# Kernel tuning notes

Measured on AMD Instinct MI355X. Metric: run time of the kernel, lower is better.

The kernel has to match this reference:

```python
"""One inference step of a single-layer hybrid decoder trunk (parallel gated branches).

Each layer: u = RMSNorm(x); one combined input projection of u is split into
  - RG-LRU branch (width D_RNN): width-4 causal depthwise conv -> RG-LRU recurrence, times SiLU gate path
  - multi-scale causal pooling branch (width D_POOL, 4 channel groups, trailing windows 2/4/8/16):
    (trailing mean - token) -> per-group linear map -> per-channel scale, times SiLU gate path
  - memory cross-attention branch (4 heads x 256) into 256 memory tokens, times SiLU gate path
  - three per-channel merge gates (D_MODEL each).
Each branch is projected to D_MODEL by its row block of w_branch, the three are merged by
sigmoid gates, then one output projection w_out, then RMSNorm (sandwich post-norm), added to x.

Inputs:
  x_prompt (BATCH, SEQ, D_MODEL), x_sample (DEC_BATCH, DEC_SEQ, D_MODEL),
  mem_prompt (BATCH, N_MEM, D_MODEL),
  state_rglru_h (DEPTH, DEC_BATCH, D_RNN), state_conv (DEPTH, DEC_BATCH, CONV_W-1, D_RNN),
  state_pool (DEPTH, DEC_BATCH, POOL_HIST, D_POOL),
  cache_mem_k / cache_mem_v (DEPTH, DEC_BATCH, N_MEM, N_XHEADS, XHEAD_DIM), then weights.
Returns the tuple:
  (y_prompt (BATCH, SEQ, D_MODEL), y_sample (DEC_BATCH, DEC_SEQ, D_MODEL),
   new_h_prompt (DEPTH, BATCH, D_RNN), new_conv_prompt (DEPTH, BATCH, CONV_W-1, D_RNN),
   new_pool_prompt (DEPTH, BATCH, POOL_HIST, D_POOL),
   mem_k_prompt (DEPTH, BATCH, N_MEM, N_XHEADS, XHEAD_DIM), mem_v_prompt (same),
   new_h_sample (DEPTH, DEC_BATCH, D_RNN), new_conv_sample (DEPTH, DEC_BATCH, CONV_W-1, D_RNN),
   new_pool_sample (DEPTH, DEC_BATCH, POOL_HIST, D_POOL))
"""
import jax, jax.numpy as jnp
from jax import lax

D_MODEL = 2048
BATCH = 4
SEQ = 2048
DEPTH = 1
DEC_BATCH = 128
DEC_SEQ = 1
PAST_LEN = 16384

D_RNN = D_MODEL // 2
N_RNN_BLOCKS = 8
RNN_BLOCK = D_RNN // N_RNN_BLOCKS
CONV_W = 4
LRU_C = 8.0
D_POOL = D_MODEL // 2
POOL_WINDOWS = (2, 4, 8, 16)
N_POOL_GROUPS = len(POOL_WINDOWS)
POOL_GROUP = D_POOL // N_POOL_GROUPS
POOL_HIST = max(POOL_WINDOWS) - 1
N_MEM = 256
N_XHEADS = 4
XHEAD_DIM = D_MODEL // 8
D_X = N_XHEADS * XHEAD_DIM
N_BRANCH = 3
D_MIX = D_RNN + D_POOL + D_X
D_IN = 2 * D_MIX + N_BRANCH * D_MODEL
EPS = 1e-6


def rmsnorm(x, g):
    xf = x.astype(jnp.float32)
    y = xf * lax.rsqrt(jnp.mean(xf * xf, axis=-1, keepdims=True) + EPS)
    return (y * g.astype(jnp.float32)).astype(x.dtype)


def causal_conv(x, buf, w, b):
    L = x.shape[1]
    ext = jnp.concatenate([buf.astype(x.dtype), x], axis=1)
    out = b + sum(w[k] * ext[:, k:k + L] for k in range(CONV_W))
    return out, ext[:, -(CONV_W - 1):]


def rg_lru(x, h0, w_a, b_a, w_x, b_x, lam):
    B, L, _ = x.shape
    xb = x.reshape(B, L, N_RNN_BLOCKS, RNN_BLOCK)
    r = jax.nn.sigmoid((jnp.einsum('blnd,nde->blne', xb, w_a).reshape(B, L, D_RNN) + b_a).astype(jnp.float32))
    i = jax.nn.sigmoid((jnp.einsum('blnd,nde->blne', xb, w_x).reshape(B, L, D_RNN) + b_x).astype(jnp.float32))
    log_a = -LRU_C * r * jax.nn.softplus(-lam.astype(jnp.float32))
    a = jnp.exp(log_a)
    mult = jnp.sqrt(-jnp.expm1(2.0 * log_a))
    bterm = mult * i * x.astype(jnp.float32)
    bterm = bterm.at[:, 0].add(a[:, 0] * h0.astype(jnp.float32))

    def combine(lhs, rhs):
        a1, b1 = lhs
        a2, b2 = rhs
        return a1 * a2, a2 * b1 + b2

    _, h = lax.associative_scan(combine, (a, bterm), axis=1)
    return h.astype(x.dtype), h[:, -1].astype(x.dtype)


def pool_mix(x, hist, pos, w_pool, pool_scale):
    L = x.shape[1]
    ext = jnp.concatenate([hist.astype(jnp.float32), x.astype(jnp.float32)], axis=1)
    cs = jnp.concatenate([jnp.zeros_like(ext[:, :1]), jnp.cumsum(ext, axis=1)], axis=1)
    end = cs[:, POOL_HIST + 1:POOL_HIST + 1 + L]
    xf = x.astype(jnp.float32)
    outs = []
    for g, w in enumerate(POOL_WINDOWS):
        c0, c1 = g * POOL_GROUP, (g + 1) * POOL_GROUP
        start = cs[:, POOL_HIST + 1 - w:POOL_HIST + 1 - w + L, c0:c1]
        cnt = jnp.minimum(pos + 1, w).astype(jnp.float32)[None, :, None]
        d = (end[..., c0:c1] - start) / cnt - xf[..., c0:c1]
        outs.append(jnp.einsum('bld,de->ble', d, w_pool[g].astype(jnp.float32)))
    out = jnp.concatenate(outs, axis=-1) * pool_scale.astype(jnp.float32)
    return out.astype(x.dtype), ext[:, -POOL_HIST:].astype(x.dtype)


def mem_kv(mem, g_mem, w_kv):
    B, M, _ = mem.shape
    kv = rmsnorm(mem, g_mem) @ w_kv
    k, v = jnp.split(kv, 2, axis=-1)
    return k.reshape(B, M, N_XHEADS, XHEAD_DIM), v.reshape(B, M, N_XHEADS, XHEAD_DIM)


def cross_attn(q, k, v):
    B, L = q.shape[:2]
    s = jnp.einsum('blhd,bmhd->bhlm', q, k).astype(jnp.float32) * (XHEAD_DIM ** -0.5)
    p = jax.nn.softmax(s, axis=-1)
    o = jnp.einsum('bhlm,bmhd->blhd', p.astype(v.dtype), v)
    return o.reshape(B, L, D_X)


def layer(x, pos, conv_buf, h0, pool_hist, mem_k, mem_v, g_pre, w_in, conv_w, conv_b,
          w_rg_a, b_rg_a, w_rg_x, b_rg_x, lru_lambda, w_pool, pool_scale, w_branch, w_out, g_post):
    B, L, _ = x.shape
    u = rmsnorm(x, g_pre)
    z = u @ w_in
    cuts = [D_RNN, 2 * D_RNN, 2 * D_RNN + D_POOL, 2 * D_RNN + 2 * D_POOL,
            2 * D_RNN + 2 * D_POOL + D_X, 2 * D_MIX]
    xr, gr, xp, gp, q, gx, gates = jnp.split(z, cuts, axis=-1)
    xr_c, new_conv = causal_conv(xr, conv_buf, conv_w, conv_b)
    h, h_last = rg_lru(xr_c, h0, w_rg_a, b_rg_a, w_rg_x, b_rg_x, lru_lambda)
    o_r = h * jax.nn.silu(gr)
    o_p, new_hist = pool_mix(xp, pool_hist, pos, w_pool, pool_scale)
    o_p = o_p * jax.nn.silu(gp)
    o_x = cross_attn(q.reshape(B, L, N_XHEADS, XHEAD_DIM), mem_k, mem_v) * jax.nn.silu(gx)
    y_r = o_r @ w_branch[:D_RNN]
    y_p = o_p @ w_branch[D_RNN:D_RNN + D_POOL]
    y_x = o_x @ w_branch[D_RNN + D_POOL:]
    gs = jax.nn.sigmoid(gates.astype(jnp.float32)).reshape(B, L, N_BRANCH, D_MODEL).astype(x.dtype)
    merged = gs[:, :, 0] * y_r + gs[:, :, 1] * y_p + gs[:, :, 2] * y_x
    out = merged @ w_out
    return x + rmsnorm(out, g_post), new_conv, h_last, new_hist


def setup_inputs(seed: int = 0) -> dict:
    key = jax.random.key(seed)
    ks = jax.random.split(key, 32)
    f32 = jnp.float32

    def nrm(k, shape, scale):
        return jax.random.normal(k, shape, f32) * scale

    a0 = jax.random.uniform(ks[12], (DEPTH, D_RNN), f32, 0.9, 0.999) ** (1.0 / LRU_C)
    return {
        'x_prompt': nrm(ks[0], (BATCH, SEQ, D_MODEL), 1.0),
        'x_sample': nrm(ks[1], (DEC_BATCH, DEC_SEQ, D_MODEL), 1.0),
        'mem_prompt': nrm(ks[2], (BATCH, N_MEM, D_MODEL), 1.0),
        'state_rglru_h': nrm(ks[3], (DEPTH, DEC_BATCH, D_RNN), 0.5),
        'state_conv': nrm(ks[4], (DEPTH, DEC_BATCH, CONV_W - 1, D_RNN), 1.0),
        'state_pool': nrm(ks[5], (DEPTH, DEC_BATCH, POOL_HIST, D_POOL), 1.0),
        'cache_mem_k': nrm(ks[6], (DEPTH, DEC_BATCH, N_MEM, N_XHEADS, XHEAD_DIM), 1.0),
        'cache_mem_v': nrm(ks[7], (DEPTH, DEC_BATCH, N_MEM, N_XHEADS, XHEAD_DIM), 1.0),
        'g_pre': 1.0 + nrm(ks[8], (DEPTH, D_MODEL), 0.05),
        'w_in': nrm(ks[9], (DEPTH, D_MODEL, D_IN), D_MODEL ** -0.5),
        'conv_w': nrm(ks[10], (DEPTH, CONV_W, D_RNN), CONV_W ** -0.5),
        'conv_b': nrm(ks[11], (DEPTH, D_RNN), 0.02),
        'w_rg_a': nrm(ks[13], (DEPTH, N_RNN_BLOCKS, RNN_BLOCK, RNN_BLOCK), RNN_BLOCK ** -0.5),
        'b_rg_a': nrm(ks[14], (DEPTH, D_RNN), 0.02),
        'w_rg_x': nrm(ks[15], (DEPTH, N_RNN_BLOCKS, RNN_BLOCK, RNN_BLOCK), RNN_BLOCK ** -0.5),
        'b_rg_x': nrm(ks[16], (DEPTH, D_RNN), 0.02),
        'lru_lambda': jnp.log(a0) - jnp.log1p(-a0),
        'w_pool': nrm(ks[17], (DEPTH, N_POOL_GROUPS, POOL_GROUP, POOL_GROUP), POOL_GROUP ** -0.5),
        'pool_scale': 1.0 + nrm(ks[18], (DEPTH, D_POOL), 0.05),
        'g_mem': 1.0 + nrm(ks[19], (DEPTH, D_MODEL), 0.05),
        'w_kv': nrm(ks[20], (DEPTH, D_MODEL, 2 * D_X), D_MODEL ** -0.5),
        'w_branch': nrm(ks[21], (DEPTH, D_MIX, D_MODEL), (D_MIX // N_BRANCH) ** -0.5),
        'w_out': nrm(ks[22], (DEPTH, D_MODEL, D_MODEL), D_MODEL ** -0.5),
        'g_post': 1.0 + nrm(ks[23], (DEPTH, D_MODEL), 0.05),
    }


def reference(x_prompt, x_sample, mem_prompt, state_rglru_h, state_conv, state_pool,
              cache_mem_k, cache_mem_v, g_pre, w_in, conv_w, conv_b, w_rg_a, b_rg_a,
              w_rg_x, b_rg_x, lru_lambda, w_pool, pool_scale, g_mem, w_kv, w_branch,
              w_out, g_post):
    B, S, _ = x_prompt.shape
    pos_p = jnp.arange(S, dtype=jnp.int32)
    pos_s = PAST_LEN + jnp.arange(x_sample.shape[1], dtype=jnp.int32)
    yp, ys = x_prompt, x_sample
    hp_l, cp_l, pp_l, mk_l, mv_l, hs_l, cs_l, ps_l = [], [], [], [], [], [], [], []
    for l in range(DEPTH):
        lw = (g_pre[l], w_in[l], conv_w[l], conv_b[l], w_rg_a[l], b_rg_a[l], w_rg_x[l],
              b_rg_x[l], lru_lambda[l], w_pool[l], pool_scale[l], w_branch[l], w_out[l], g_post[l])
        mk, mv = mem_kv(mem_prompt, g_mem[l], w_kv[l])
        zc = jnp.zeros((B, CONV_W - 1, D_RNN), yp.dtype)
        zh = jnp.zeros((B, D_RNN), yp.dtype)
        zp = jnp.zeros((B, POOL_HIST, D_POOL), yp.dtype)
        yp, c_p, h_p, p_p = layer(yp, pos_p, zc, zh, zp, mk, mv, *lw)
        ys, c_s, h_s, p_s = layer(ys, pos_s, state_conv[l], state_rglru_h[l], state_pool[l],
                                  cache_mem_k[l], cache_mem_v[l], *lw)
        hp_l.append(h_p); cp_l.append(c_p); pp_l.append(p_p); mk_l.append(mk); mv_l.append(mv)
        hs_l.append(h_s); cs_l.append(c_s); ps_l.append(p_s)
    new_h_prompt = jnp.stack(hp_l)
    new_conv_prompt = jnp.stack(cp_l)
    new_pool_prompt = jnp.stack(pp_l)
    mem_k_prompt = jnp.stack(mk_l)
    mem_v_prompt = jnp.stack(mv_l)
    new_h_sample = jnp.stack(hs_l)
    new_conv_sample = jnp.stack(cs_l)
    new_pool_sample = jnp.stack(ps_l)
    return (yp, ys, new_h_prompt, new_conv_prompt, new_pool_prompt, mem_k_prompt, mem_v_prompt,
            new_h_sample, new_conv_sample, new_pool_sample)
```

## Files before the change

kernel.hip:

```cpp
#include <hip/hip_runtime.h>
#include <hip/hip_cooperative_groups.h>
#include <cstdio>
#include <cstdint>
namespace cg = cooperative_groups;

#define LAS __attribute__((address_space(3)))
typedef unsigned short bf16_t;
typedef short bf16x8 __attribute__((ext_vector_type(8)));
typedef short bf16x4 __attribute__((ext_vector_type(4)));
typedef float f32x4 __attribute__((ext_vector_type(4)));
typedef float f32x2 __attribute__((ext_vector_type(2)));
typedef unsigned u32x4 __attribute__((ext_vector_type(4)));
typedef unsigned u32x2 __attribute__((ext_vector_type(2)));

#ifndef MK_N_LAUNCHES
#define MK_N_LAUNCHES 1
#endif
#ifndef CG_SEAM_MASK
#define CG_SEAM_MASK 0
#endif
#define USE_CG_SEAM(k) (((CG_SEAM_MASK) >> (k)) & 1)
#ifndef PROBE_REPEAT
#define PROBE_REPEAT -1
#endif
// ... 253 lines not shown
    __syncthreads();
    if (tid == 0) {
        (void)__hip_atomic_fetch_add(cnt, 1u, __ATOMIC_RELAXED, __HIP_MEMORY_SCOPE_AGENT);
        unsigned spins = 0;
        while (__hip_atomic_load(cnt, __ATOMIC_RELAXED, __HIP_MEMORY_SCOPE_AGENT) < (unsigned)NSL) { __builtin_amdgcn_s_sleep(2); if (++spins > (1u << 21)) break; }
        __builtin_amdgcn_fence(__ATOMIC_ACQUIRE, "agent"); asm volatile("s_waitcnt vmcnt(0)" ::: "memory");
    }
    __syncthreads();
    unsigned mask = 0;
    if (NSL >= 1 && ks == 0) mask = share_body<NSL, HALF, 0>(acc, slabs, tid);
    if (NSL >= 2 && ks == 1) mask = share_body<NSL, HALF, (NSL >= 2 ? 1 : 0)>(acc, slabs, tid);
    if (NSL >= 3 && ks == 2) mask = share_body<NSL, HALF, (NSL >= 3 ? 2 : 0)>(acc, slabs, tid);
    if (NSL >= 4 && ks == 3) mask = share_body<NSL, HALF, (NSL >= 4 ? 3 : 0)>(acc, slabs, tid);
    if (NSL >= 5 && ks == 4) mask = share_body<NSL, HALF, (NSL >= 5 ? 4 : 0)>(acc, slabs, tid);
    if (NSL >= 6 && ks == 5) mask = share_body<NSL, HALF, (NSL >= 6 ? 5 : 0)>(acc, slabs, tid);
    return mask;
}

__device__ __forceinline__ void publish_count(unsigned* ctr) {
    asm volatile("s_waitcnt vmcnt(0)" ::: "memory"); __syncthreads();
    if (threadIdx.x == 0) { __builtin_amdgcn_fence(__ATOMIC_RELEASE, "agent"); asm volatile("s_waitcnt vmcnt(0)" ::: "memory"); __hip_atomic_fetch_add(ctr, 1u, __ATOMIC_RELAXED, __HIP_MEMORY_SCOPE_AGENT); }
}
__device__ __forceinline__ void publish_count_wt(unsigned* ctr) {
    asm volatile("s_waitcnt vmcnt(0)" ::: "memory"); __syncthreads();
    if (threadIdx.x == 0) __hip_atomic_fetch_add(ctr, 1u, __ATOMIC_RELAXED, __HIP_MEMORY_SCOPE_AGENT);
}
__device__ __forceinline__ void poll_count(unsigned* ctr, unsigned need) {
    unsigned spins = 0;
    while (__hip_atomic_load(ctr, __ATOMIC_RELAXED, __HIP_MEMORY_SCOPE_AGENT) < need) { __builtin_amdgcn_s_sleep(4); if (++spins > (1u << 21)) break; }
    __builtin_amdgcn_fence(__ATOMIC_ACQUIRE, "agent"); asm volatile("s_waitcnt vmcnt(0)" ::: "memory");
}

struct SchedP1 {
    int mode; int G, c; pg8::TileOrder to; const char* U; const char* WinT; const char* MEMN; const char* WkvT;
    __device__ __forceinline__ void a_ready(const pg8::Unit&) const {}
    __device__ __forceinline__ bool next(int i, pg8::Unit& u) const {
        const int L = i * G + c;
        int e;
        if (mode == 1) e = L;
        else { if (L < 32 * 48) { int pm, pn; to.map(L, pm, pn); u.A = U + (size_t)pm * 256 * 2048 * 2; u.B = WinT + (size_t)pn * 256 * 2048 * 2; u.pm = pm; u.pn = pn; u.kind = 0; u.nt = 32; u.half = 0; u.ks = 0; u.grp = 0; return true; }
            if (mode == 0) return false;
            e = L - 32 * 48; }
        if (e >= 80) return false;
        u.nt = 32; u.ks = 0; u.grp = 0;
        if (e < 32) { const int pm = e & 3, pn = e >> 2;
            u.A = MEMN + (size_t)pm * 256 * 2048 * 2; u.B = WkvT + (size_t)pn * 256 * 2048 * 2; u.pm = pm; u.pn = pn; u.kind = 2; u.half = 0; }
        else { const int t = e - 32;
            u.A = U + (size_t)32 * 256 * 2048 * 2; u.B = WinT + (size_t)t * 256 * 2048 * 2; u.pm = 32; u.pn = t; u.kind = 1; u.half = 1; }
        return true;
    }
};
template <bool EXTRA>
struct EpiP1T {
    bf16_t* Z; float* out; bf16_t* KB; bf16_t* VT; float* slabs; unsigned* cnt; volatile LAS unsigned* misc; unsigned* done; LAS unsigned char* ldsx;
    __device__ __forceinline__ void publish(int which) const {
        asm volatile("s_waitcnt vmcnt(0)" ::: "memory"); __syncthreads();
        if (threadIdx.x == 0) __hip_atomic_fetch_add(done + 64 * which, 1u, __ATOMIC_RELAXED, __HIP_MEMORY_SCOPE_AGENT);
    }
    __device__ __forceinline__ void operator()(f32x4 (&acc)[2][2][4][2], const pg8::Unit& u, int wr, int wc, int fr, int fq) const {
        const int row0 = u.pm * 256 + wr * 64 + fr, col0 = u.pn * 256 + wc * 32 + 8 * fq;
        unsigned cm = 0xffffu;

        if (!EXTRA || u.kind != 2) {
            const int seg = u.pn >> 2;
            const int act = (seg >= 6) ? 2 : ((seg & 1) ? 1 : 0);
#pragma unroll
            for (int ai = 0; ai < 2; ++ai) { if (ai == 1 && u.half) break;
#pragma unroll
                for (int m = 0; m < 4; ++m) { bf16_t* rowp = Z + (size_t)(row0 + ai * 128 + m * 16) * DIN + col0;
#pragma unroll
                    for (int bj = 0; bj < 2; ++bj) { if (EXTRA && !((cm >> ((ai * 2 + bj) * 4 + m)) & 1u)) continue;
                        f32x4 v0 = acc[ai][bj][m][0], v1 = acc[ai][bj][m][1];
                        if (act == 1) {
#pragma unroll
                            for (int j = 0; j < 4; ++j) { v0[j] = silu_f(v0[j]); v1[j] = silu_f(v1[j]); } }
                        else if (act == 2) {
#pragma unroll
                            for (int j = 0; j < 4; ++j) { v0[j] = sigmoid_f(v0[j]); v1[j] = sigmoid_f(v1[j]); } }
                        u32x4 w; w.x = cvt_pk_bf16(v0[0], v0[1]); w.y = cvt_pk_bf16(v0[2], v0[3]); w.z = cvt_pk_bf16(v1[0], v1[1]); w.w = cvt_pk_bf16(v1[2], v1[3]);
                        if (!EXTRA) __builtin_nontemporal_store(w, (u32x4*)(rowp + bj * 128));
                        else __builtin_amdgcn_raw_buffer_store_b128(w, __builtin_amdgcn_make_buffer_rsrc((void*)Z, (short)0, (int)((size_t)MPAD * DIN * 2), 0x00020000), (unsigned)((row0 + ai * 128 + m * 16) * DIN + col0 + bj * 128) * 2u, 0, 16); } } }
            if (EXTRA) publish(1);
        } else {
            const bool isV = u.pn >= 4;
            const int c0 = isV ? col0 - 1024 : col0;
            float* ob = out + (isV ? OFF_MEMV : OFF_MEMK);
            const __amdgpu_buffer_rsrc_t kvrs = __builtin_amdgcn_make_buffer_rsrc((void*)(isV ? VT : KB), (short)0, 1024 * 1024 * 2, 0x00020000);
#pragma unroll
            for (int ai = 0; ai < 2; ++ai)
#pragma unroll
                for (int m = 0; m < 4; ++m) { const int row = row0 + ai * 128 + m * 16;
#pragma unroll
                    for (int bj = 0; bj < 2; ++bj) { if (!((cm >> ((ai * 2 + bj) * 4 + m)) & 1u)) continue;
                        const f32x4 v0 = acc[ai][bj][m][0], v1 = acc[ai][bj][m][1]; const int col = c0 + bj * 128;
                        __builtin_nontemporal_store(v0, (f32x4*)(ob + (size_t)row * 1024 + col)); __builtin_nontemporal_store(v1, (f32x4*)(ob + (size_t)row * 1024 + col + 4));
                        u32x4 w; w.x = cvt_pk_bf16(v0[0], v0[1]); w.y = cvt_pk_bf16(v0[2], v0[3]); w.z = cvt_pk_bf16(v1[0], v1[1]); w.w = cvt_pk_bf16(v1[2], v1[3]);
                        if (!isV) __builtin_amdgcn_raw_buffer_store_b128(w, kvrs, (unsigned)(row * 1024 + col) * 2u, 0, 16);
                        else {
                            LAS unsigned char* pc = ldsx + 131072 + (threadIdx.x >> 6) * 1024;
                            *(LAS u32x4*)(pc + fr * 64 + fq * 16) = w;
                            asm volatile("s_waitcnt lgkmcnt(0)" ::: "memory");
                            const int lane = threadIdx.x & 63, tc = lane >> 1, th = lane & 1;
                            const LAS bf16_t* rp = (const LAS bf16_t*)(pc + (8 * th) * 64 + tc * 2);
                            u32x4 t; t.x = (unsigned)rp[0 * 32] | ((unsigned)rp[1 * 32] << 16); t.y = (unsigned)rp[2 * 32] | ((unsigned)rp[3 * 32] << 16);
                            t.z = (unsigned)rp[4 * 32] | ((unsigned)rp[5 * 32] << 16); t.w = (unsigned)rp[6 * 32] | ((unsigned)rp[7 * 32] << 16);
                            const int colb = (u.pn - 4) * 256 + wc * 32 + bj * 128, rowb = u.pm * 256 + wr * 64 + ai * 128 + m * 16;
                            __builtin_amdgcn_raw_buffer_store_b128(t, kvrs, (unsigned)((colb + tc) * 1024 + rowb + 8 * th) * 2u, 0, 16);
                            asm volatile("s_waitcnt lgkmcnt(0)" ::: "memory"); } } }
            publish(0);
        }
    }
};
__device__ __forceinline__ void wait_done(unsigned* done) {
    if (threadIdx.x == 0) { unsigned spins = 0;
        while (__hip_atomic_load(done, __ATOMIC_RELAXED, __HIP_MEMORY_SCOPE_AGENT) < 32u || __hip_atomic_load(done + 64, __ATOMIC_RELAXED, __HIP_MEMORY_SCOPE_AGENT) < 48u) { __builtin_amdgcn_s_sleep(8); if (++spins > (1u << 21)) break; }
        __builtin_amdgcn_fence(__ATOMIC_ACQUIRE, "agent"); asm volatile("s_waitcnt vmcnt(0)" ::: "memory"); }
    __syncthreads();
}
struct SchedP3 {
    int G, c; pg8::TileOrder to; const char* OALL; const char* WbT;
    __device__ __forceinline__ void a_ready(const pg8::Unit&) const {}
    __device__ __forceinline__ bool next(int i, pg8::Unit& u) const {
        const int nmine = (32 * 8 - c + G - 1) / G;
        if (i < 3 * nmine) { const int ti = i / 3, j = i - 3 * ti; const int L = ti * G + c;
            int pm, pn; to.map(L, pm, pn);
            u.A = OALL + ((size_t)pm * 256 * DMIX + (size_t)j * 1024) * 2; u.B = WbT + ((size_t)pn * 256 * DMIX + (size_t)j * 1024) * 2; u.pm = pm; u.pn = pn; u.kind = 0; u.aux = j; u.nt = 16; u.half = 0; u.ks = 0; u.grp = 0; return true; }
        const int e = (i - 3 * nmine) * G + c;
        if (e >= 48) return false;
        const int pn = e / 6, r = e - 6 * pn, j = r >> 1, k2 = r & 1;
        u.A = OALL + ((size_t)32 * 256 * DMIX + (size_t)j * 1024 + (size_t)k2 * 512) * 2; u.B = WbT + ((size_t)pn * 256 * DMIX + (size_t)j * 1024 + (size_t)k2 * 512) * 2;
        u.pm = 32; u.pn = pn; u.kind = 1; u.aux = j; u.nt = 8; u.half = 1; u.ks = r; u.grp = pn; return true;
    }
};
struct EpiP3 {
    const bf16_t* Z; bf16_t* PART; bf16_t* MERGED; float* slabs; unsigned* cnt; volatile LAS unsigned* misc; unsigned* done3;
    __device__ __forceinline__ void operator()(f32x4 (&acc)[2][2][4][2], const pg8::Unit& u, int wr, int wc, int fr, int fq) const {
        const int row0 = u.pm * 256 + wr * 64 + fr, col0 = u.pn * 256 + wc * 32 + 8 * fq, j = u.aux;
        if (u.kind == 0) {
            const __amdgpu_buffer_rsrc_t mrs = __builtin_amdgcn_make_buffer_rsrc((void*)MERGED, (short)0, (int)((size_t)MPAD * DM * 2), 0x00020000);
#pragma unroll
            for (int ai = 0; ai < 2; ++ai)
#pragma unroll
                for (int m = 0; m < 4; ++m) { const size_t row = (size_t)(row0 + ai * 128 + m * 16);
#pragma unroll
                    for (int bj = 0; bj < 2; ++bj) { const int col = col0 + bj * 128;
                        const u32x4 g = __builtin_nontemporal_load((const u32x4*)(Z + row * DIN + ZC_GT + j * DM + col));
                        f32x4 p0 = (f32x4){0.f, 0.f, 0.f, 0.f}, p1 = p0;
                        if (j > 0) { const u32x4 pp = *(const u32x4*)(PART + row * DM + col); p0 = (f32x4){bf_lo(pp.x), bf_hi(pp.x), bf_lo(pp.y), bf_hi(pp.y)}; p1 = (f32x4){bf_lo(pp.z), bf_hi(pp.z), bf_lo(pp.w), bf_hi(pp.w)}; }
                        const f32x4 a0 = acc[ai][bj][m][0], a1 = acc[ai][bj][m][1];
                        p0[0] += bf_lo(g.x) * a0[0]; p0[1] += bf_hi(g.x) * a0[1]; p0[2] += bf_lo(g.y) * a0[2]; p0[3] += bf_hi(g.y) * a0[3];
                        p1[0] += bf_lo(g.z) * a1[0]; p1[1] += bf_hi(g.z) * a1[1]; p1[2] += bf_lo(g.w) * a1[2]; p1[3] += bf_hi(g.w) * a1[3];
                        u32x4 w; w.x = cvt_pk_bf16(p0[0], p0[1]); w.y = cvt_pk_bf16(p0[2], p0[3]); w.z = cvt_pk_bf16(p1[0], p1[1]); w.w = cvt_pk_bf16(p1[2], p1[3]);
                        if (j < 2) *(u32x4*)(PART + row * DM + col) = w;
                        else __builtin_amdgcn_raw_buffer_store_b128(w, mrs, (unsigned)(row * DM + col) * 2u, 0, 16); } }
            if (j == 2) publish_count_wt(done3 + 64 * u.pm);
        } else {
#pragma unroll
            for (int m = 0; m < 4; ++m) { const size_t row = (size_t)(row0 + m * 16);
#pragma unroll
                for (int bj = 0; bj < 2; ++bj) { const int col = col0 + bj * 128;
                    const u32x4 g = __builtin_nontemporal_load((const u32x4*)(Z + row * DIN + ZC_GT + j * DM + col));
                    f32x4& a0 = acc[0][bj][m][0]; f32x4& a1 = acc[0][bj][m][1];
                    a0[0] *= bf_lo(g.x); a0[1] *= bf_hi(g.x); a0[2] *= bf_lo(g.y); a0[3] *= bf_hi(g.y);
                    a1[0] *= bf_lo(g.z); a1[1] *= bf_hi(g.z); a1[2] *= bf_lo(g.w); a1[3] *= bf_hi(g.w); } }
            const __amdgpu_buffer_rsrc_t mrs2 = __builtin_amdgcn_make_buffer_rsrc((void*)MERGED, (short)0, (int)((size_t)MPAD * DM * 2), 0x00020000);
            const unsigned cm = splitk_share<6, true>(acc, slabs + (size_t)u.grp * 6 * SLAB_FLOATS, u.ks, cnt + 64 * u.grp, misc);
#pragma unroll
            for (int m = 0; m < 4; ++m) { const size_t row = (size_t)(row0 + m * 16);
#pragma unroll
                for (int bj = 0; bj < 2; ++bj) { if (!((cm >> (bj * 4 + m)) & 1u)) continue;
                    const int col = col0 + bj * 128; const f32x4 p0 = acc[0][bj][m][0], p1 = acc[0][bj][m][1];
                    u32x4 w; w.x = cvt_pk_bf16(p0[0], p0[1]); w.y = cvt_pk_bf16(p0[2], p0[3]); w.z = cvt_pk_bf16(p1[0], p1[1]); w.w = cvt_pk_bf16(p1[2], p1[3]);
                    __builtin_amdgcn_raw_buffer_store_b128(w, mrs2, (unsigned)(row * DM + col) * 2u, 0, 16); } }
            publish_count_wt(done3 + 64 * 32);
        }
    }
};
struct SchedP4 {
    int G, c; pg8::TileOrder to; const char* MERGED; const char* WoT; unsigned* done3;
    __device__ __forceinline__ bool next(int i, pg8::Unit& u) const {
        const int L = i * G + c;
        if (L < 32 * 8) { int pm, pn; to.map(L, pm, pn);
            u.A = MERGED + (size_t)pm * 256 * DM * 2; u.B = WoT + (size_t)pn * 256 * DM * 2; u.pm = pm; u.pn = pn; u.kind = 0; u.aux = 0; u.nt = 32; u.half = 0; u.ks = 0; u.grp = 0; return true; }
        const int e = L - 32 * 8 - 48;
        if (e < 0 || e >= 32) return false;
        const int pn = e >> 2, ks = e & 3;
        u.A = MERGED + ((size_t)32 * 256 * DM + (size_t)ks * 512) * 2; u.B = WoT + ((size_t)pn * 256 * DM + (size_t)ks * 512) * 2; u.pm = 32; u.pn = pn; u.kind = 1; u.aux = 0; u.nt = 8; u.half = 1; u.ks = ks; u.grp = pn; return true;
    }
    __device__ __forceinline__ void a_ready(const pg8::Unit& n) const {
        if (threadIdx.x == 0) poll_count(done3 + 64 * n.pm, n.kind == 0 ? 8u : 48u);
        asm volatile("" ::: "memory"); __builtin_amdgcn_s_barrier(); asm volatile("" ::: "memory");
    }
};
struct EpiP4 {
    bf16_t* OUTF; float* slabs; unsigned* cnt; volatile LAS unsigned* misc; unsigned* done4;
    __device__ __forceinline__ void operator()(f32x4 (&acc)[2][2][4][2], const pg8::Unit& u, int wr, int wc, int fr, int fq) const {
        const int row0 = u.pm * 256 + wr * 64 + fr, col0 = u.pn * 256 + wc * 32 + 8 * fq;
        const __amdgpu_buffer_rsrc_t ors = __builtin_amdgcn_make_buffer_rsrc((void*)OUTF, (short)0, (int)((size_t)MPAD * DM * 2), 0x00020000);
        unsigned cm = 0xffffu;
        if (u.kind != 0) cm = splitk_share<4, true>(acc, slabs + (size_t)u.grp * 4 * SLAB_FLOATS, u.ks, cnt + 64 * u.grp, misc);
#pragma unroll
        for (int ai = 0; ai < 2; ++ai) { if (ai == 1 && u.half) break;
#pragma unroll
            for (int m = 0; m < 4; ++m) { const unsigned ooff = (unsigned)((row0 + ai * 128 + m * 16) * DM + col0) * 2u;
#pragma unroll
                for (int bj = 0; bj < 2; ++bj) { if (!((cm >> ((ai * 2 + bj) * 4 + m)) & 1u)) continue;
                    const f32x4 v0 = acc[ai][bj][m][0], v1 = acc[ai][bj][m][1];
                    u32x4 w; w.x = cvt_pk_bf16(v0[0], v0[1]); w.y = cvt_pk_bf16(v0[2], v0[3]); w.z = cvt_pk_bf16(v1[0], v1[1]); w.w = cvt_pk_bf16(v1[2], v1[3]);
                    __builtin_amdgcn_raw_buffer_store_b128(w, ors, ooff, bj * 256, 16); } } }
        publish_count_wt(done4 + 64 * u.pm);
    }
};

__device__ __forceinline__ void p0_transpose_item(const float* W, int N, bf16_t* WT, int ldt, LAS float* scr, int kb, int nb, int lane) {
    const int k0 = 64 * kb, n0 = 64 * nb;
    f32x4 v[16];
#pragma unroll
    for (int i = 0; i < 16; ++i) { const int idx = lane + 64 * i; v[i] = __builtin_nontemporal_load((const f32x4*)(W + (size_t)(k0 + (idx >> 4)) * N + n0 + 4 * (idx & 15))); }
#pragma unroll
    for (int i = 0; i < 16; ++i) { const int idx = lane + 64 * i, kr = idx >> 4; *(LAS f32x4*)(scr + kr * 68 + ((4 * (idx & 15)) ^ (((kr >> 3) & 3) << 3))) = v[i]; }
    asm volatile("s_waitcnt lgkmcnt(0)" ::: "memory");
    const int c = lane & 7;
#pragma unroll
    for (int j = 0; j < 8; ++j) { const int n = (lane >> 3) + 8 * j; const LAS float* s = scr + (8 * c) * 68 + (n ^ ((c & 3) << 3));
        u32x4 o; o.x = pk2(s[0 * 68], s[1 * 68]); o.y = pk2(s[2 * 68], s[3 * 68]); o.z = pk2(s[4 * 68], s[5 * 68]); o.w = pk2(s[6 * 68], s[7 * 68]);
        *(u32x4*)(WT + (size_t)(n0 + n) * ldt + k0 + 8 * c) = o; }
    asm volatile("s_waitcnt lgkmcnt(0)" ::: "memory");
}
__device__ __forceinline__ void rms_row_to_bf16(const float* xrow, const float* g, bf16_t* orow, int lane) {
    const f32x4* xr = (const f32x4*)xrow + lane; const f32x4* gr = (const f32x4*)g + lane;
    f32x4 v[8]; float s = 0.f;
#pragma unroll
    for (int j = 0; j < 8; ++j) { v[j] = __builtin_nontemporal_load(xr + 64 * j); s += (v[j].x * v[j].x + v[j].y * v[j].y) + (v[j].z * v[j].z + v[j].w * v[j].w); }
    const float rs = 1.0f / sqrtf(wave_sum(s) * (1.0f / DM) + EPS);
    u32x2* o8 = (u32x2*)orow + lane;
#pragma unroll
    for (int j = 0; j < 8; ++j) { const f32x4 gg = gr[64 * j]; u32x2 w; w.x = pk2(v[j].x * rs * gg.x, v[j].y * rs * gg.y); w.y = pk2(v[j].z * rs * gg.z, v[j].w * rs * gg.w); o8[64 * j] = w; }
// ... 372 lines not shown
#pragma unroll
          for (int k = 0; k < 4; ++k) PS[lane + 64 * k] = v[k] * inv; } }
    __syncthreads();
    { f32x4 a = (f32x4){0.f, 0.f, 0.f, 0.f};
#pragma unroll
      for (int i = 0; i < 32; ++i) { const float p = PS[32 * wid + i]; a += v4[i] * p; }
      *(LAS f32x4*)(PO + wid * 256 + 4 * lane) = a; }
    __syncthreads();
    if (tid < 256) { float o = 0.f;
#pragma unroll
        for (int w = 0; w < 8; ++w) o += PO[w * 256 + tid];
        const float gx = bf2f(Z[(size_t)(MP + s) * DIN + ZC_GX + h * 256 + tid]);
        OALL[(size_t)(MP + s) * DMIX + 2048 + h * 256 + tid] = (bf16_t)f2bf(o * gx); }
}

__device__ __forceinline__ void p5_rows(const Params& P, int m0, int mstep, int mend, int lane) {
    const bf16_t* OUTB = (const bf16_t*)(P.ws + WS_OUTB);
    for (int m = m0; m < mend; m += mstep) {
        const u32x4* orow = (const u32x4*)(OUTB + (size_t)m * DM) + lane;
        const f32x4* xrow = (const f32x4*)(m < MP ? P.x_prompt + (size_t)m * DM : P.x_sample + (size_t)(m - MP) * DM) + 2 * lane;
        const f32x4* gr = (const f32x4*)P.g_post + 2 * lane;
        u32x4 v[4]; f32x4 xa[4], xb[4]; float s = 0.f;
#pragma unroll
        for (int j = 0; j < 4; ++j) { v[j] = orow[64 * j]; xa[j] = xrow[128 * j]; xb[j] = xrow[128 * j + 1]; }
#pragma unroll
        for (int j = 0; j < 4; ++j) { const float a0 = bf_lo(v[j].x), a1 = bf_hi(v[j].x), a2 = bf_lo(v[j].y), a3 = bf_hi(v[j].y), a4 = bf_lo(v[j].z), a5 = bf_hi(v[j].z), a6 = bf_lo(v[j].w), a7 = bf_hi(v[j].w);
            s += ((a0 * a0 + a1 * a1) + (a2 * a2 + a3 * a3)) + ((a4 * a4 + a5 * a5) + (a6 * a6 + a7 * a7)); }
        const float rs = 1.0f / sqrtf(wave_sum(s) * (1.0f / DM) + EPS);
        f32x4* yrow = (f32x4*)(P.out + OFF_Y + (size_t)m * DM) + 2 * lane;
#pragma unroll
        for (int j = 0; j < 4; ++j) { const f32x4 g0 = gr[128 * j], g1 = gr[128 * j + 1];
            const f32x4 o0 = (f32x4){bf_lo(v[j].x), bf_hi(v[j].x), bf_lo(v[j].y), bf_hi(v[j].y)}, o1 = (f32x4){bf_lo(v[j].z), bf_hi(v[j].z), bf_lo(v[j].w), bf_hi(v[j].w)};
            yrow[128 * j] = xa[j] + o0 * rs * g0; yrow[128 * j + 1] = xb[j] + o1 * rs * g1; }
    }
}

__global__ void __launch_bounds__(512, 2) fwd_kernel(Params P) {
    extern __shared__ __attribute__((aligned(16))) unsigned char lds_raw[];
    LAS unsigned char* lds = (LAS unsigned char*)lds_raw;
    cg::grid_group grid = cg::this_grid();
    const int tid = threadIdx.x, lane = tid & 63, wave = __builtin_amdgcn_readfirstlane(tid >> 6);
    const int G = gridDim.x;
    const int lo = P.ph_lo, hi = P.ph_hi;
    volatile LAS unsigned* MISC = (volatile LAS unsigned*)(lds + LDS_MISC_OFF);
    if (tid < 16) MISC[tid] = 0u;
    __syncthreads();
    const XcdBarrier xbar = xcd_barrier_post((unsigned*)(P.ws + WS_CTL), MISC);
#define GSYNC(k) do { if (USE_CG_SEAM(k)) grid.sync(); else xcd_barrier(xbar); } while (0)
#define IN(k) (lo <= (k) && (k) < hi)
#define BOTH(k) (IN(k) && IN((k) + 1))
    if (IN(0)) { if (PROBE_REPEAT == 0) { p0_prologue(P, lds, G, wave, lane); GSYNC(9); } p0_prologue(P, lds, G, wave, lane); if (BOTH(0)) GSYNC(0); }
    if (IN(1)) {
        SchedP1 S; S.mode = 0; S.G = G; S.c = blockIdx.x; S.to.init(32, 48); S.U = (const char*)(P.ws + WS_U); S.WinT = (const char*)(P.ws + WS_WINT); S.MEMN = (const char*)(P.ws + WS_MEMN); S.WkvT = (const char*)(P.ws + WS_WKVT);
        EpiP1T<false> E; E.Z = (bf16_t*)(P.ws + WS_Z); E.out = P.out; E.KB = (bf16_t*)(P.ws + WS_KB); E.VT = (bf16_t*)(P.ws + WS_VT); E.slabs = (float*)(P.ws + WS_OALL); E.cnt = (unsigned*)(P.ws + WS_CTL) + CW_CNT + 64 * CNT_P1S; E.misc = MISC; E.done = (unsigned*)(P.ws + WS_CTL) + CW_DONE; E.ldsx = lds;
        if (PROBE_REPEAT == 1) { pg8::gemm_phase<EpiP1T<false>, SchedP1>(lds, 2048, 2048, S, E); GSYNC(9); }
        pg8::gemm_phase<EpiP1T<false>, SchedP1>(lds, 2048, 2048, S, E);
        if (BOTH(1)) GSYNC(9);
    }
    if (IN(2)) {
        constexpr int U_RGP = 256, U_RGS = 32, U_ATT = 256, U_PP = 256, U_PS = 32, U_SA = 512;
        constexpr int NU = U_RGP + U_RGS + U_ATT + U_PP + U_PS + U_SA;
        unsigned* done = (unsigned*)(P.ws + WS_CTL) + CW_DONE;
        { SchedP1 S; S.mode = 1; S.G = G; S.c = blockIdx.x; S.to.init(32, 48); S.U = (const char*)(P.ws + WS_U); S.WinT = (const char*)(P.ws + WS_WINT); S.MEMN = (const char*)(P.ws + WS_MEMN); S.WkvT = (const char*)(P.ws + WS_WKVT);
          EpiP1T<true> E; E.Z = (bf16_t*)(P.ws + WS_Z); E.out = P.out; E.KB = (bf16_t*)(P.ws + WS_KB); E.VT = (bf16_t*)(P.ws + WS_VT); E.slabs = (float*)(P.ws + WS_PART); E.cnt = (unsigned*)(P.ws + WS_CTL) + CW_CNT + 64 * CNT_P1S; E.misc = MISC; E.done = done; E.ldsx = lds;
          pg8::gemm_phase<EpiP1T<true>, SchedP1>(lds, 2048, 2048, S, E); }
        if (G == 256) {
            const int c = blockIdx.x;
            deferred_prep(P, lds, G, wave, lane);
            pool_unit<false>(P, lds, c >> 6, (c >> 4) & 3, c & 15);
            rglru_unit<false>(P, lds, c >> 6, (c >> 3) & 7, c & 7);
            wait_done(done);
            attn_unit(P, lds, c >> 6, (c >> 4) & 3, c & 15);
            {
              const int s0 = c < 80 ? c : (c < 160 ? 80 + 3 * (c - 80) : 320 + 2 * (c - 160)), ns = c < 80 ? 1 : (c < 160 ? 3 : 2);
              for (int k = 0; k < ns; ++k) sattn_unit(P, lds, (s0 + k) >> 2, (s0 + k) & 3); }
            if (c >= 224) rglru_unit<true>(P, lds, 0, (c - 224) >> 2, (c - 224) & 3);
            else if (c >= 192) pool_unit<true>(P, lds, 0, (c - 192) >> 3, (c - 192) & 7);
        } else {
        deferred_prep(P, lds, G, wave, lane);
        wait_done(done);
        for (int u = blockIdx.x; u < NU; u += G) {
            int r = u;
            if (r < U_RGP) { rglru_unit<false>(P, lds, r >> 6, (r >> 3) & 7, r & 7); continue; } r -= U_RGP;
            if (r < U_RGS) { rglru_unit<true>(P, lds, 0, r >> 2, r & 3); continue; } r -= U_RGS;
            if (r < U_ATT) { attn_unit(P, lds, r >> 6, (r >> 4) & 3, r & 15); continue; } r -= U_ATT;
            if (r < U_PP) { pool_unit<false>(P, lds, r >> 6, (r >> 4) & 3, r & 15); continue; } r -= U_PP;
            if (r < U_PS) { pool_unit<true>(P, lds, 0, r >> 3, r & 7); continue; } r -= U_PS;
            sattn_unit(P, lds, r >> 2, r & 3);
        }
        }
        __syncthreads();
        if (BOTH(2)) GSYNC(9);
    }
    if (IN(3)) {
        SchedP3 S; S.G = G; S.c = blockIdx.x; S.to.init(32, 8); S.OALL = (const char*)(P.ws + WS_OALL); S.WbT = (const char*)(P.ws + WS_WBT);
        EpiP3 E; E.Z = (const bf16_t*)(P.ws + WS_Z); E.PART = (bf16_t*)(P.ws + WS_PART); E.MERGED = (bf16_t*)(P.ws + WS_MERGED); E.slabs = (float*)(P.ws + WS_U); E.cnt = (unsigned*)(P.ws + WS_CTL) + CW_CNT + 64 * CNT_P3S; E.misc = MISC; E.done3 = (unsigned*)(P.ws + WS_CTL) + CW_DONE + 128;
        pg8::gemm_phase<EpiP3, SchedP3>(lds, DMIX, DMIX, S, E);
        if (BOTH(3) && !IN(4)) GSYNC(9);
    }
    if (IN(4)) {
        SchedP4 S; S.G = G; S.c = blockIdx.x; S.to.init(32, 8); S.MERGED = (const char*)(P.ws + WS_MERGED); S.WoT = (const char*)(P.ws + WS_WOT); S.done3 = (unsigned*)(P.ws + WS_CTL) + CW_DONE + 128;
        { pg8::Unit u0; if (S.next(0, u0)) { if (tid == 0) poll_count(S.done3 + 64 * u0.pm, u0.kind == 0 ? 8u : 48u); } __syncthreads(); }
        EpiP4 E; E.OUTF = (bf16_t*)(P.ws + WS_OUTB); E.slabs = (float*)(P.ws + WS_U + 16 * MiB); E.cnt = (unsigned*)(P.ws + WS_CTL) + CW_CNT + 64 * CNT_P4S; E.misc = MISC; E.done4 = (unsigned*)(P.ws + WS_CTL) + CW_DONE4;
        pg8::gemm_phase<EpiP4, SchedP4>(lds, DM, DM, S, E);
        if (BOTH(4) && G != 256) GSYNC(9);
    }
    if (IN(5)) {
        if (G == 256 && IN(4)) {
            unsigned* done4 = (unsigned*)(P.ws + WS_CTL) + CW_DONE4;
            pg8::TileOrder to; to.init(32, 8); int pm, pn; to.map(blockIdx.x, pm, pn);
            if (tid == 0) poll_count(done4 + 64 * pm, 8u);
            __syncthreads();
            p5_rows(P, pm * 256 + pn * 32 + wave, 8, pm * 256 + pn * 32 + 32, lane);
            if (blockIdx.x >= 80 && blockIdx.x < 96) {
                if (tid == 0) poll_count(done4 + 64 * 32, 32u);
                __syncthreads();
                p5_rows(P, MP + ((int)blockIdx.x - 80) * 8 + wave, 8, MP + ((int)blockIdx.x - 80) * 8 + 8, lane);
            }
        } else p5_rows(P, blockIdx.x * 8 + wave, G * 8, MTOT, lane);
    }
#undef IN
#undef BOTH
}

extern "C" void kernel_launch(void* const* d_in, const int* in_sizes, int n_in, void* d_out, int out_size, void* d_ws, size_t ws_size, hipStream_t stream) {
    static int grid = 0;
    if (grid == 0) {
        if (n_in != 24 || (size_t)out_size != OUT_TOTAL || ws_size < WS_END) { fprintf(stderr, "kernel_launch: unexpected problem (n_in %d, out %d, ws %zu); nothing launched\n", n_in, out_size, ws_size); grid = -1; return; }
        int dev = 0, cus = 0, per_cu = 0;
        if (hipGetDevice(&dev) != hipSuccess || hipDeviceGetAttribute(&cus, hipDeviceAttributeMultiprocessorCount, dev) != hipSuccess) { grid = -1; return; }
        if (hipFuncSetAttribute((const void*)fwd_kernel, hipFuncAttributeMaxDynamicSharedMemorySize, LDS_BYTES) != hipSuccess) { fprintf(stderr, "kernel_launch: hipFuncSetAttribute failed\n"); grid = -1; return; }
        if (hipOccupancyMaxActiveBlocksPerMultiprocessor(&per_cu, (const void*)fwd_kernel, 512, LDS_BYTES) != hipSuccess || per_cu < 1) { fprintf(stderr, "kernel_launch: occupancy query failed (%d)\n", per_cu); (void)hipGetLastError(); grid = -1; return; }
        grid = cus * per_cu;
    }
    if (grid < 0) return;
    Params p{};
    p.x_prompt = (const float*)d_in[0]; p.x_sample = (const float*)d_in[1]; p.mem = (const float*)d_in[2]; p.st_h = (const float*)d_in[3]; p.st_conv = (const float*)d_in[4]; p.st_pool = (const float*)d_in[5];
    p.cache_k = (const float*)d_in[6]; p.cache_v = (const float*)d_in[7]; p.g_pre = (const float*)d_in[8]; p.w_in = (const float*)d_in[9]; p.conv_w = (const float*)d_in[10]; p.conv_b = (const float*)d_in[11];
    p.w_rg_a = (const float*)d_in[12]; p.b_rg_a = (const float*)d_in[13]; p.w_rg_x = (const float*)d_in[14]; p.b_rg_x = (const float*)d_in[15]; p.lam = (const float*)d_in[16]; p.w_pool = (const float*)d_in[17];
    p.pool_scale = (const float*)d_in[18]; p.g_mem = (const float*)d_in[19]; p.w_kv = (const float*)d_in[20]; p.w_branch = (const float*)d_in[21]; p.w_out = (const float*)d_in[22]; p.g_post = (const float*)d_in[23];
    p.out = (float*)d_out; p.ws = (unsigned char*)d_ws;
    if (hipMemsetAsync((char*)d_ws + WS_CTL, 0, CTL_ZERO_BYTES, stream) != hipSuccess) { fprintf(stderr, "kernel_launch: memset failed\n"); return; }
#if MK_N_LAUNCHES == 1
    p.ph_lo = 0; p.ph_hi = 6;
    void* args[] = {&p};
    hipError_t e = hipLaunchCooperativeKernel((const void*)fwd_kernel, dim3(grid), dim3(512), args, LDS_BYTES, stream);
    if (e != hipSuccess) fprintf(stderr, "kernel_launch: cooperative launch failed: %s (grid %d)\n", hipGetErrorString(e), grid);
#else
    for (int ph = 0; ph < 6; ++ph) { p.ph_lo = ph; p.ph_hi = ph + 1; hipLaunchKernelGGL(fwd_kernel, dim3(grid), dim3(512), LDS_BYTES, stream, p); }
#endif
}
```

Before: 746.0 us.

## Reassign tail units by tile position, batch epilogue loads, simplify K/V stores

In phases 3 and 4, when the grid has 256 blocks, the extra decode-row units are now given to blocks chosen by tile position: early-tile blocks in phase 3, middle-tile blocks in phase 4. They are no longer appended after each block's main tiles. The phase-5 decode-row normalisation moves to a different set of blocks for the same reason. The phase-3 epilogue now issues all gate and partial-sum loads before the math so the loads can overlap. Phase-1 K/V stores drop the LDS transpose and buffer stores in favour of plain stores and scalar strided bf16 writes for V^T, with a release fence added before publishing completion.

```diff
diff --git a/kernel.hip b/kernel.hip
--- a/kernel.hip
+++ b/kernel.hip
@@ -329,10 +329,10 @@
 };
 template <bool EXTRA>
 struct EpiP1T {
-    bf16_t* Z; float* out; bf16_t* KB; bf16_t* VT; float* slabs; unsigned* cnt; volatile LAS unsigned* misc; unsigned* done; LAS unsigned char* ldsx;
+    bf16_t* Z; float* out; bf16_t* KB; bf16_t* VT; float* slabs; unsigned* cnt; volatile LAS unsigned* misc; unsigned* done;
     __device__ __forceinline__ void publish(int which) const {
         asm volatile("s_waitcnt vmcnt(0)" ::: "memory"); __syncthreads();
-        if (threadIdx.x == 0) __hip_atomic_fetch_add(done + 64 * which, 1u, __ATOMIC_RELAXED, __HIP_MEMORY_SCOPE_AGENT);
+        if (threadIdx.x == 0) { __builtin_amdgcn_fence(__ATOMIC_RELEASE, "agent"); asm volatile("s_waitcnt vmcnt(0)" ::: "memory"); __hip_atomic_fetch_add(done + 64 * which, 1u, __ATOMIC_RELAXED, __HIP_MEMORY_SCOPE_AGENT); }
     }
     __device__ __forceinline__ void operator()(f32x4 (&acc)[2][2][4][2], const pg8::Unit& u, int wr, int wc, int fr, int fq) const {
         const int row0 = u.pm * 256 + wr * 64 + fr, col0 = u.pn * 256 + wc * 32 + 8 * fq;
@@ -355,14 +355,12 @@
 #pragma unroll
                             for (int j = 0; j < 4; ++j) { v0[j] = sigmoid_f(v0[j]); v1[j] = sigmoid_f(v1[j]); } }
                         u32x4 w; w.x = cvt_pk_bf16(v0[0], v0[1]); w.y = cvt_pk_bf16(v0[2], v0[3]); w.z = cvt_pk_bf16(v1[0], v1[1]); w.w = cvt_pk_bf16(v1[2], v1[3]);
-                        if (!EXTRA) __builtin_nontemporal_store(w, (u32x4*)(rowp + bj * 128));
-                        else __builtin_amdgcn_raw_buffer_store_b128(w, __builtin_amdgcn_make_buffer_rsrc((void*)Z, (short)0, (int)((size_t)MPAD * DIN * 2), 0x00020000), (unsigned)((row0 + ai * 128 + m * 16) * DIN + col0 + bj * 128) * 2u, 0, 16); } } }
+                        __builtin_nontemporal_store(w, (u32x4*)(rowp + bj * 128)); } } }
             if (EXTRA) publish(1);
         } else {
             const bool isV = u.pn >= 4;
             const int c0 = isV ? col0 - 1024 : col0;
             float* ob = out + (isV ? OFF_MEMV : OFF_MEMK);
-            const __amdgpu_buffer_rsrc_t kvrs = __builtin_amdgcn_make_buffer_rsrc((void*)(isV ? VT : KB), (short)0, 1024 * 1024 * 2, 0x00020000);
 #pragma unroll
             for (int ai = 0; ai < 2; ++ai)
 #pragma unroll
@@ -371,19 +369,11 @@
                     for (int bj = 0; bj < 2; ++bj) { if (!((cm >> ((ai * 2 + bj) * 4 + m)) & 1u)) continue;
                         const f32x4 v0 = acc[ai][bj][m][0], v1 = acc[ai][bj][m][1]; const int col = c0 + bj * 128;
                         __builtin_nontemporal_store(v0, (f32x4*)(ob + (size_t)row * 1024 + col)); __builtin_nontemporal_store(v1, (f32x4*)(ob + (size_t)row * 1024 + col + 4));
-                        u32x4 w; w.x = cvt_pk_bf16(v0[0], v0[1]); w.y = cvt_pk_bf16(v0[2], v0[3]); w.z = cvt_pk_bf16(v1[0], v1[1]); w.w = cvt_pk_bf16(v1[2], v1[3]);
-                        if (!isV) __builtin_amdgcn_raw_buffer_store_b128(w, kvrs, (unsigned)(row * 1024 + col) * 2u, 0, 16);
+                        if (!isV) { u32x4 w; w.x = cvt_pk_bf16(v0[0], v0[1]); w.y = cvt_pk_bf16(v0[2], v0[3]); w.z = cvt_pk_bf16(v1[0], v1[1]); w.w = cvt_pk_bf16(v1[2], v1[3]);
+                            *(u32x4*)(KB + (size_t)row * 1024 + col) = w; }
                         else {
-                            LAS unsigned char* pc = ldsx + 131072 + (threadIdx.x >> 6) * 1024;
-                            *(LAS u32x4*)(pc + fr * 64 + fq * 16) = w;
-                            asm volatile("s_waitcnt lgkmcnt(0)" ::: "memory");
-                            const int lane = threadIdx.x & 63, tc = lane >> 1, th = lane & 1;
-                            const LAS bf16_t* rp = (const LAS bf16_t*)(pc + (8 * th) * 64 + tc * 2);
-                            u32x4 t; t.x = (unsigned)rp[0 * 32] | ((unsigned)rp[1 * 32] << 16); t.y = (unsigned)rp[2 * 32] | ((unsigned)rp[3 * 32] << 16);
-                            t.z = (unsigned)rp[4 * 32] | ((unsigned)rp[5 * 32] << 16); t.w = (unsigned)rp[6 * 32] | ((unsigned)rp[7 * 32] << 16);
-                            const int colb = (u.pn - 4) * 256 + wc * 32 + bj * 128, rowb = u.pm * 256 + wr * 64 + ai * 128 + m * 16;
-                            __builtin_amdgcn_raw_buffer_store_b128(t, kvrs, (unsigned)((colb + tc) * 1024 + rowb + 8 * th) * 2u, 0, 16);
-                            asm volatile("s_waitcnt lgkmcnt(0)" ::: "memory"); } } }
+#pragma unroll
+                            for (int j = 0; j < 4; ++j) { VT[(size_t)(col + j) * 1024 + row] = (bf16_t)f2bf(v0[j]); VT[(size_t)(col + 4 + j) * 1024 + row] = (bf16_t)f2bf(v1[j]); } } } }
             publish(0);
         }
     }
@@ -399,10 +389,15 @@
     __device__ __forceinline__ void a_ready(const pg8::Unit&) const {}
     __device__ __forceinline__ bool next(int i, pg8::Unit& u) const {
         const int nmine = (32 * 8 - c + G - 1) / G;
-        if (i < 3 * nmine) { const int ti = i / 3, j = i - 3 * ti; const int L = ti * G + c;
+        int e = 48;
+        if (G == 256) {
+            int qm, qn; to.map(c, qm, qn);
+            if (qm < 6) { if (i == 0) e = qm * 8 + qn; else i -= 1; }
+        }
+        if (e >= 48 && i < 3 * nmine) { const int ti = i / 3, j = i - 3 * ti; const int L = ti * G + c;
             int pm, pn; to.map(L, pm, pn);
             u.A = OALL + ((size_t)pm * 256 * DMIX + (size_t)j * 1024) * 2; u.B = WbT + ((size_t)pn * 256 * DMIX + (size_t)j * 1024) * 2; u.pm = pm; u.pn = pn; u.kind = 0; u.aux = j; u.nt = 16; u.half = 0; u.ks = 0; u.grp = 0; return true; }
-        const int e = (i - 3 * nmine) * G + c;
+        if (G != 256) e = (i - 3 * nmine) * G + c;
         if (e >= 48) return false;
         const int pn = e / 6, r = e - 6 * pn, j = r >> 1, k2 = r & 1;
         u.A = OALL + ((size_t)32 * 256 * DMIX + (size_t)j * 1024 + (size_t)k2 * 512) * 2; u.B = WbT + ((size_t)pn * 256 * DMIX + (size_t)j * 1024 + (size_t)k2 * 512) * 2;
@@ -416,20 +411,29 @@
         if (u.kind == 0) {
             const __amdgpu_buffer_rsrc_t mrs = __builtin_amdgcn_make_buffer_rsrc((void*)MERGED, (short)0, (int)((size_t)MPAD * DM * 2), 0x00020000);
 #pragma unroll
-            for (int ai = 0; ai < 2; ++ai)
+            for (int ai = 0; ai < 2; ++ai) {
+                u32x4 g[4][2], pp[4][2];
+#pragma unroll
+                for (int m = 0; m < 4; ++m)
+#pragma unroll
+                    for (int bj = 0; bj < 2; ++bj) g[m][bj] = __builtin_nontemporal_load((const u32x4*)(Z + (size_t)(row0 + ai * 128 + m * 16) * DIN + ZC_GT + j * DM + col0 + bj * 128));
+#pragma unroll
+                for (int m = 0; m < 4; ++m)
+#pragma unroll
+                    for (int bj = 0; bj < 2; ++bj) { pp[m][bj] = (u32x4){0u, 0u, 0u, 0u}; if (j > 0) pp[m][bj] = *(const u32x4*)(PART + (size_t)(row0 + ai * 128 + m * 16) * DM + col0 + bj * 128); }
 #pragma unroll
                 for (int m = 0; m < 4; ++m) { const size_t row = (size_t)(row0 + ai * 128 + m * 16);
 #pragma unroll
                     for (int bj = 0; bj < 2; ++bj) { const int col = col0 + bj * 128;
-                        const u32x4 g = __builtin_nontemporal_load((const u32x4*)(Z + row * DIN + ZC_GT + j * DM + col));
-                        f32x4 p0 = (f32x4){0.f, 0.f, 0.f, 0.f}, p1 = p0;
-                        if (j > 0) { const u32x4 pp = *(const u32x4*)(PART + row * DM + col); p0 = (f32x4){bf_lo(pp.x), bf_hi(pp.x), bf_lo(pp.y), bf_hi(pp.y)}; p1 = (f32x4){bf_lo(pp.z), bf_hi(pp.z), bf_lo(pp.w), bf_hi(pp.w)}; }
+                        const u32x4 gg = g[m][bj], q = pp[m][bj];
+                        f32x4 p0 = (f32x4){bf_lo(q.x), bf_hi(q.x), bf_lo(q.y), bf_hi(q.y)}, p1 = (f32x4){bf_lo(q.z), bf_hi(q.z), bf_lo(q.w), bf_hi(q.w)};
                         const f32x4 a0 = acc[ai][bj][m][0], a1 = acc[ai][bj][m][1];
-                        p0[0] += bf_lo(g.x) * a0[0]; p0[1] += bf_hi(g.x) * a0[1]; p0[2] += bf_lo(g.y) * a0[2]; p0[3] += bf_hi(g.y) * a0[3];
-                        p1[0] += bf_lo(g.z) * a1[0]; p1[1] += bf_hi(g.z) * a1[1]; p1[2] += bf_lo(g.w) * a1[2]; p1[3] += bf_hi(g.w) * a1[3];
+                        p0[0] += bf_lo(gg.x) * a0[0]; p0[1] += bf_hi(gg.x) * a0[1]; p0[2] += bf_lo(gg.y) * a0[2]; p0[3] += bf_hi(gg.y) * a0[3];
+                        p1[0] += bf_lo(gg.z) * a1[0]; p1[1] += bf_hi(gg.z) * a1[1]; p1[2] += bf_lo(gg.w) * a1[2]; p1[3] += bf_hi(gg.w) * a1[3];
                         u32x4 w; w.x = cvt_pk_bf16(p0[0], p0[1]); w.y = cvt_pk_bf16(p0[2], p0[3]); w.z = cvt_pk_bf16(p1[0], p1[1]); w.w = cvt_pk_bf16(p1[2], p1[3]);
                         if (j < 2) *(u32x4*)(PART + row * DM + col) = w;
                         else __builtin_amdgcn_raw_buffer_store_b128(w, mrs, (unsigned)(row * DM + col) * 2u, 0, 16); } }
+            }
             if (j == 2) publish_count_wt(done3 + 64 * u.pm);
         } else {
 #pragma unroll
@@ -459,7 +463,10 @@
         const int L = i * G + c;
         if (L < 32 * 8) { int pm, pn; to.map(L, pm, pn);
             u.A = MERGED + (size_t)pm * 256 * DM * 2; u.B = WoT + (size_t)pn * 256 * DM * 2; u.pm = pm; u.pn = pn; u.kind = 0; u.aux = 0; u.nt = 32; u.half = 0; u.ks = 0; u.grp = 0; return true; }
-        const int e = L - 32 * 8 - 48;
+        int e = L - 32 * 8 - 48;
+        if (G == 256) {
+            if (i != 1) return false;
+            int qm, qn; to.map(c, qm, qn); e = (qm >= 8 && qm < 12) ? (qm - 8) * 8 + qn : -1; }
         if (e < 0 || e >= 32) return false;
         const int pn = e >> 2, ks = e & 3;
         u.A = MERGED + ((size_t)32 * 256 * DM + (size_t)ks * 512) * 2; u.B = WoT + ((size_t)pn * 256 * DM + (size_t)ks * 512) * 2; u.pm = 32; u.pn = pn; u.kind = 1; u.aux = 0; u.nt = 8; u.half = 1; u.ks = ks; u.grp = pn; return true;
@@ -938,7 +945,7 @@
     if (IN(0)) { if (PROBE_REPEAT == 0) { p0_prologue(P, lds, G, wave, lane); GSYNC(9); } p0_prologue(P, lds, G, wave, lane); if (BOTH(0)) GSYNC(0); }
     if (IN(1)) {
         SchedP1 S; S.mode = 0; S.G = G; S.c = blockIdx.x; S.to.init(32, 48); S.U = (const char*)(P.ws + WS_U); S.WinT = (const char*)(P.ws + WS_WINT); S.MEMN = (const char*)(P.ws + WS_MEMN); S.WkvT = (const char*)(P.ws + WS_WKVT);
-        EpiP1T<false> E; E.Z = (bf16_t*)(P.ws + WS_Z); E.out = P.out; E.KB = (bf16_t*)(P.ws + WS_KB); E.VT = (bf16_t*)(P.ws + WS_VT); E.slabs = (float*)(P.ws + WS_OALL); E.cnt = (unsigned*)(P.ws + WS_CTL) + CW_CNT + 64 * CNT_P1S; E.misc = MISC; E.done = (unsigned*)(P.ws + WS_CTL) + CW_DONE; E.ldsx = lds;
+        EpiP1T<false> E; E.Z = (bf16_t*)(P.ws + WS_Z); E.out = P.out; E.KB = (bf16_t*)(P.ws + WS_KB); E.VT = (bf16_t*)(P.ws + WS_VT); E.slabs = (float*)(P.ws + WS_OALL); E.cnt = (unsigned*)(P.ws + WS_CTL) + CW_CNT + 64 * CNT_P1S; E.misc = MISC; E.done = (unsigned*)(P.ws + WS_CTL) + CW_DONE;
         if (PROBE_REPEAT == 1) { pg8::gemm_phase<EpiP1T<false>, SchedP1>(lds, 2048, 2048, S, E); GSYNC(9); }
         pg8::gemm_phase<EpiP1T<false>, SchedP1>(lds, 2048, 2048, S, E);
         if (BOTH(1)) GSYNC(9);
@@ -948,7 +955,7 @@
         constexpr int NU = U_RGP + U_RGS + U_ATT + U_PP + U_PS + U_SA;
         unsigned* done = (unsigned*)(P.ws + WS_CTL) + CW_DONE;
         { SchedP1 S; S.mode = 1; S.G = G; S.c = blockIdx.x; S.to.init(32, 48); S.U = (const char*)(P.ws + WS_U); S.WinT = (const char*)(P.ws + WS_WINT); S.MEMN = (const char*)(P.ws + WS_MEMN); S.WkvT = (const char*)(P.ws + WS_WKVT);
-          EpiP1T<true> E; E.Z = (bf16_t*)(P.ws + WS_Z); E.out = P.out; E.KB = (bf16_t*)(P.ws + WS_KB); E.VT = (bf16_t*)(P.ws + WS_VT); E.slabs = (float*)(P.ws + WS_PART); E.cnt = (unsigned*)(P.ws + WS_CTL) + CW_CNT + 64 * CNT_P1S; E.misc = MISC; E.done = done; E.ldsx = lds;
+          EpiP1T<true> E; E.Z = (bf16_t*)(P.ws + WS_Z); E.out = P.out; E.KB = (bf16_t*)(P.ws + WS_KB); E.VT = (bf16_t*)(P.ws + WS_VT); E.slabs = (float*)(P.ws + WS_PART); E.cnt = (unsigned*)(P.ws + WS_CTL) + CW_CNT + 64 * CNT_P1S; E.misc = MISC; E.done = done;
           pg8::gemm_phase<EpiP1T<true>, SchedP1>(lds, 2048, 2048, S, E); }
         if (G == 256) {
             const int c = blockIdx.x;
@@ -998,10 +1005,11 @@
             if (tid == 0) poll_count(done4 + 64 * pm, 8u);
             __syncthreads();
             p5_rows(P, pm * 256 + pn * 32 + wave, 8, pm * 256 + pn * 32 + 32, lane);
-            if (blockIdx.x >= 80 && blockIdx.x < 96) {
+            if (pm >= 12 && pm < 14) {
+                const int sr = ((pm - 12) * 8 + pn) * 8;
                 if (tid == 0) poll_count(done4 + 64 * 32, 32u);
                 __syncthreads();
-                p5_rows(P, MP + ((int)blockIdx.x - 80) * 8 + wave, 8, MP + ((int)blockIdx.x - 80) * 8 + 8, lane);
+                p5_rows(P, MP + sr + wave, 8, MP + sr + 8, lane);
             }
         } else p5_rows(P, blockIdx.x * 8 + wave, G * 8, MTOT, lane);
     }
```

After: 738.3 us. No clear change (-1.0%).
